# Optimization experiments

Measured on AMD Instinct MI355X. Metric: run time of the kernel, lower is better.

## Reference

```python
"""Two-layer hybrid bidirectional encoder trunk.

Layer i uses token mixer (i mod 2): layer 0 is dilated sliding-window attention
(LongNet-style mixture of dilations), layer 1 is grouped-query attention with 2-D
axial rotary over the token grid. Every layer also cross-attends (4 heads) into
256 memory tokens. One combined input projection feeds mixer heads, memory query
heads and a SiLU gate path; the concatenated head outputs are gated and passed
through one output projection, then added to the residual stream.

Inputs:  x (BATCH, SEQ, D_MODEL), mem (BATCH, 256, D_MODEL), plus weights.
Output:  (BATCH, SEQ, D_MODEL).
"""
import jax, jax.numpy as jnp
from jax import lax

D_MODEL = 1024
BATCH = 8
SEQ = 4096
DEPTH = 2

HEAD_DIM = 128
N_MEM_TOK = 256
MEM_HEADS = 4
MEM_W = MEM_HEADS * HEAD_DIM
A_GROUPS = ((128, 1), (512, 4), (2048, 16))
N_A_GROUPS = len(A_GROUPS)
A_HEADS = 8
A_W = A_HEADS * HEAD_DIM
B_Q_HEADS = 8
B_KV_HEADS = 2
B_GROUP = B_Q_HEADS // B_KV_HEADS
B_W = B_Q_HEADS * HEAD_DIM
B_KV_W = B_KV_HEADS * HEAD_DIM
MIX_W = A_W
BRANCH_W = MIX_W + MEM_W
IN_A = 3 * N_A_GROUPS * A_W + MEM_W + BRANCH_W
IN_B = B_W + 2 * B_KV_W + MEM_W + BRANCH_W
ROPE_THETA = 500000.0
ROT_DIM_A = HEAD_DIM // 4
AXIAL_THETA = 10000.0
GRID_W = 64
Q_BLOCK = 128
EPS = 1e-6
N_A = (DEPTH + 1) // 2
N_B = DEPTH // 2


def rmsnorm(x, g):
    xf = x.astype(jnp.float32)
    y = xf * lax.rsqrt(jnp.mean(xf * xf, axis=-1, keepdims=True) + EPS)
    return (y * g.astype(jnp.float32)).astype(x.dtype)


def rope_angles(pos, dim, theta):
    inv = theta ** (-jnp.arange(0, dim, 2, dtype=jnp.float32) / dim)
    return pos.astype(jnp.float32)[:, None] * inv[None, :]


def apply_rope(x, ang):
    half = ang.shape[-1]
    rd = 2 * half
    shape = (1, ang.shape[0]) + (1,) * (x.ndim - 3) + (half,)
    cos = jnp.cos(ang).reshape(shape)
    sin = jnp.sin(ang).reshape(shape)
    xf = x.astype(jnp.float32)
    x1 = xf[..., :half]
    x2 = xf[..., half:rd]
    out = jnp.concatenate([x1 * cos - x2 * sin, x2 * cos + x1 * sin, xf[..., rd:]], axis=-1)
    return out.astype(x.dtype)


def dilated_window_attention(q, k, v, window, dilation):
    '''q,k,v (B,S,H,E). Query t attends to t + j*dilation, |j| <= window/(2*dilation).
    Keys are gathered by stride (residue classes mod dilation), then banded blocks.
    Returns output (B,S,H,E) and log-sum-exp of scores (B,S,H).'''
    Bn, S, H, E = q.shape
    r = window // (2 * dilation)
    L = S // dilation
    nb = -(-L // r)
    Lp = nb * r

    def sub(a):
        return a.reshape(Bn, L, dilation, H, E).transpose(0, 2, 1, 3, 4)

    qb = jnp.pad(sub(q), ((0, 0), (0, 0), (0, Lp - L), (0, 0), (0, 0))).reshape(Bn, dilation, nb, r, H, E)

    def key_blocks(a):
        ap = jnp.pad(sub(a), ((0, 0), (0, 0), (r, Lp - L + r), (0, 0), (0, 0)))
        ap = ap.reshape(Bn, dilation, nb + 2, r, H, E)
        return jnp.concatenate([ap[:, :, :-2], ap[:, :, 1:-1], ap[:, :, 2:]], axis=3)

    kb = key_blocks(k)
    vb = key_blocks(v)
    qi = jnp.arange(nb)[:, None, None] * r + jnp.arange(r)[None, :, None]
    kj = (jnp.arange(nb)[:, None, None] - 1) * r + jnp.arange(3 * r)[None, None, :]
    valid = (jnp.abs(qi - kj) <= r) & (kj >= 0) & (kj < L)
    s = jnp.einsum('bdnqhe,bdnkhe->bdnhqk', qb, kb).astype(jnp.float32)
    s = jnp.where(valid[None, None, :, None], s, -jnp.inf)
    m = jnp.max(s, axis=-1, keepdims=True)
    p = jnp.exp(s - m)
    den = jnp.sum(p, axis=-1, keepdims=True)
    o = jnp.einsum('bdnhqk,bdnkhe->bdnqhe', (p / den).astype(v.dtype), vb)
    lse = (m + jnp.log(den))[..., 0]
    o = o.reshape(Bn, dilation, Lp, H, E)[:, :, :L].transpose(0, 2, 1, 3, 4).reshape(Bn, S, H, E)
    lse = lse.transpose(0, 1, 2, 4, 3).reshape(Bn, dilation, Lp, H)[:, :, :L]
    lse = lse.transpose(0, 2, 1, 3).reshape(Bn, S, H)
    return o, lse


def mixer_dilated(qkv, qn_g, kn_g, ang):
    Bn, S, _ = qkv.shape
    qkv = qkv.reshape(Bn, S, 3, N_A_GROUPS, A_HEADS, HEAD_DIM)
    q = rmsnorm(qkv[:, :, 0], qn_g[:, None, :])
    k = rmsnorm(qkv[:, :, 1], kn_g[:, None, :])
    v = qkv[:, :, 2]
    q = apply_rope(q, ang) * (HEAD_DIM ** -0.5)
    k = apply_rope(k, ang)
    outs, lses = [], []
    for g, (window, dilation) in enumerate(A_GROUPS):
        o_g, l_g = dilated_window_attention(q[:, :, g], k[:, :, g], v[:, :, g], window, dilation)
        outs.append(o_g)
        lses.append(l_g)
    o = jnp.stack(outs, axis=2)
    w = jax.nn.softmax(jnp.stack(lses, axis=2), axis=2)
    o = jnp.sum(w[..., None].astype(o.dtype) * o, axis=2)
    return o.reshape(Bn, S, A_W)


def mixer_axial_gqa(q, k, v, qn_g, kn_g, ang):
    Bn, S, _ = q.shape
    q = rmsnorm(q.reshape(Bn, S, B_Q_HEADS, HEAD_DIM), qn_g)
    k = rmsnorm(k.reshape(Bn, S, B_KV_HEADS, HEAD_DIM), kn_g)
    v = v.reshape(Bn, S, B_KV_HEADS, HEAD_DIM)
    q = apply_rope(q, ang) * (HEAD_DIM ** -0.5)
    k = apply_rope(k, ang)
    n_qb = S // Q_BLOCK
    qb = q.reshape(Bn, n_qb, Q_BLOCK, B_KV_HEADS, B_GROUP, HEAD_DIM).transpose(1, 0, 2, 3, 4, 5)

    def block(qi):
        s = jnp.einsum('bqhge,bshe->bhgqs', qi, k).astype(jnp.float32)
        p = jax.nn.softmax(s, axis=-1).astype(v.dtype)
        return jnp.einsum('bhgqs,bshe->bqhge', p, v)

    o = lax.map(block, qb)
    return o.transpose(1, 0, 2, 3, 4, 5).reshape(Bn, S, B_W)


def memory_attention(q_mem, mem_h, w_kv, qn_g, kn_g):
    Bn, S, _ = q_mem.shape
    N = mem_h.shape[1]
    q = rmsnorm(q_mem.reshape(Bn, S, MEM_HEADS, HEAD_DIM), qn_g) * (HEAD_DIM ** -0.5)
    kv = jnp.einsum('bnd,de->bne', mem_h, w_kv).reshape(Bn, N, 2, MEM_HEADS, HEAD_DIM)
    k = rmsnorm(kv[:, :, 0], kn_g)
    v = kv[:, :, 1]
    s = jnp.einsum('bqhe,bkhe->bhqk', q, k).astype(jnp.float32)
    p = jax.nn.softmax(s, axis=-1).astype(v.dtype)
    return jnp.einsum('bhqk,bkhe->bqhe', p, v).reshape(Bn, S, MEM_W)


def setup_inputs(seed: int = 0) -> dict:
    key = jax.random.key(seed)
    ks = jax.random.split(key, 16)
    nrm = jax.random.normal
    f32 = jnp.float32
    return {
        'x': nrm(ks[0], (BATCH, SEQ, D_MODEL), f32),
        'mem': nrm(ks[1], (BATCH, N_MEM_TOK, D_MODEL), f32),
        'norm_g': 1.0 + 0.01 * nrm(ks[2], (DEPTH, D_MODEL), f32),
        'mem_norm_g': 1.0 + 0.01 * nrm(ks[3], (DEPTH, D_MODEL), f32),
        'w_mem_kv': nrm(ks[4], (DEPTH, D_MODEL, 2 * MEM_W), f32) * D_MODEL ** -0.5,
        'mem_qn_g': 1.0 + 0.01 * nrm(ks[5], (DEPTH, HEAD_DIM), f32),
        'mem_kn_g': 1.0 + 0.01 * nrm(ks[6], (DEPTH, HEAD_DIM), f32),
        'w_out': nrm(ks[7], (DEPTH, BRANCH_W, D_MODEL), f32) * BRANCH_W ** -0.5,
        'w_in_a': nrm(ks[8], (N_A, D_MODEL, IN_A), f32) * D_MODEL ** -0.5,
        'qn_a': 1.0 + 0.01 * nrm(ks[9], (N_A, N_A_GROUPS, HEAD_DIM), f32),
        'kn_a': 1.0 + 0.01 * nrm(ks[10], (N_A, N_A_GROUPS, HEAD_DIM), f32),
        'w_in_b': nrm(ks[11], (N_B, D_MODEL, IN_B), f32) * D_MODEL ** -0.5,
        'qn_b': 1.0 + 0.01 * nrm(ks[12], (N_B, HEAD_DIM), f32),
        'kn_b': 1.0 + 0.01 * nrm(ks[13], (N_B, HEAD_DIM), f32),
    }


def reference(x, mem, norm_g, mem_norm_g, w_mem_kv, mem_qn_g, mem_kn_g, w_out,
              w_in_a, qn_a, kn_a, w_in_b, qn_b, kn_b):
    S = x.shape[1]
    ROWS = S // GRID_W
    pos = jnp.arange(S, dtype=jnp.int32)
    row = jnp.repeat(jnp.arange(ROWS, dtype=jnp.int32), GRID_W)
    col = jnp.tile(jnp.arange(GRID_W, dtype=jnp.int32), ROWS)
    ang_a = rope_angles(pos, ROT_DIM_A, ROPE_THETA)
    ang_b = jnp.concatenate([rope_angles(row, HEAD_DIM // 2, AXIAL_THETA),
                             rope_angles(col, HEAD_DIM // 2, AXIAL_THETA)], axis=-1)
    for i in range(DEPTH):
        h = rmsnorm(x, norm_g[i])
        mem_h = rmsnorm(mem, mem_norm_g[i])
        j = i // 2
        if i % 2 == 0:
            proj = jnp.einsum('bsd,de->bse', h, w_in_a[j])
            n_qkv = 3 * N_A_GROUPS * A_W
            qkv = proj[..., :n_qkv]
            q_mem = proj[..., n_qkv:n_qkv + MEM_W]
            gate = proj[..., n_qkv + MEM_W:]
            o_mix = mixer_dilated(qkv, qn_a[j], kn_a[j], ang_a)
        else:
            proj = jnp.einsum('bsd,de->bse', h, w_in_b[j])
            c1 = B_W
            c2 = c1 + B_KV_W
            c3 = c2 + B_KV_W
            c4 = c3 + MEM_W
            o_mix = mixer_axial_gqa(proj[..., :c1], proj[..., c1:c2], proj[..., c2:c3],
                                    qn_b[j], kn_b[j], ang_b)
            q_mem = proj[..., c3:c4]
            gate = proj[..., c4:]
        o_mem = memory_attention(q_mem, mem_h, w_mem_kv[i], mem_qn_g[i], mem_kn_g[i])
        y = jnp.concatenate([o_mix, o_mem], axis=-1) * jax.nn.silu(gate)
        x = x + jnp.einsum('bse,ed->bsd', y, w_out[i])
    return x
```

## Files before the change

kernel.hip:

```cpp
#include <hip/hip_runtime.h>
#include <hip/hip_cooperative_groups.h>
#include <cstdio>
#include <cstdint>
#include <cmath>
#include <cstddef>
namespace cg = cooperative_groups;

#define LAS __attribute__((address_space(3)))
typedef unsigned short bf16_t;
typedef short bf16x8 __attribute__((ext_vector_type(8)));
typedef short s16x4 __attribute__((ext_vector_type(4)));
typedef float f32x4 __attribute__((ext_vector_type(4)));
typedef float f32x2 __attribute__((ext_vector_type(2)));
typedef float f32x16 __attribute__((ext_vector_type(16)));
typedef unsigned u32x4 __attribute__((ext_vector_type(4)));

constexpr int BATCH = 8, SEQ = 4096, DM = 1024, NTOK = BATCH * SEQ;
constexpr int HD = 128, NMEM = 256;
constexpr int INA = 11264, INB = 3584, BRW = 1536;
constexpr int NCH = 2, CB = BATCH / NCH, CTOK = CB * SEQ;
constexpr float EPS = 1e-6f;
constexpr float SCALE = 0.088388347648318440f;

constexpr size_t MiB = 1u << 20;
// ... 53 lines not shown
#define PG8_LDA(dst, b, h) do { _Pragma("unroll") for (int m = 0; m < 4; ++m) _Pragma("unroll") for (int k = 0; k < 2; ++k) dst[m][k] = *(const LAS bf16x8*)(lds + PG8_SA(b, h) + aoff + m * 2048 + k * 1024); } while (0)
#define PG8_LDB(dst, b, h) do { _Pragma("unroll") for (int n = 0; n < 2; ++n) _Pragma("unroll") for (int k = 0; k < 2; ++k) dst[n][k] = *(const LAS bf16x8*)(lds + PG8_SB(b, h) + boff + n * 2048 + k * 1024); } while (0)
#define PG8_MMA(ai, bj, At, Bt) do { __builtin_amdgcn_s_setprio(1); _Pragma("unroll") for (int m = 0; m < 4; ++m) _Pragma("unroll") for (int n = 0; n < 2; ++n) _Pragma("unroll") for (int k = 0; k < 2; ++k) \
        acc[ai][bj][m][n] = __builtin_amdgcn_mfma_f32_16x16x32_bf16(Bt[n][k], At[m][k], acc[ai][bj][m][n], 0, 0, 0); __builtin_amdgcn_s_setprio(0); } while (0)
#define PG8_WAIT_V(n) asm volatile("s_waitcnt vmcnt(" #n ")" ::: "memory")
#define PG8_WAIT_L(n) asm volatile("s_waitcnt lgkmcnt(" #n ")" ::: "memory")
#define PG8_BAR __builtin_amdgcn_s_barrier()
#define PG8_SCHED __builtin_amdgcn_sched_barrier(0)
    Unit cur, nxt; int ui = 0;
    if (!S.next(0, cur)) return;
    f32x4 acc[2][2][4][2];
#pragma unroll
    for (int a = 0; a < 2; ++a)
#pragma unroll
        for (int b = 0; b < 2; ++b)
#pragma unroll
            for (int m = 0; m < 4; ++m)
#pragma unroll
                for (int n = 0; n < 2; ++n) acc[a][b][m][n] = (f32x4){0.f, 0.f, 0.f, 0.f};
    bf16x8 At[4][2], B0[2][2], B1[2][2];
    const char* cA = (const char*)g.A + (size_t)cur.pm * tstep; const char* cB = (const char*)g.Bt + (size_t)cur.pn * tstep;
    PG8_STAGE(PG8_SB(0, 0), cB, voffB); PG8_STAGE(PG8_SB(0, 1), cB + hstep, voffB); PG8_STAGE(PG8_SA(0, 0), cA, voffA); PG8_STAGE(PG8_SA(0, 1), cA + hstep, voffA);
    if (wr == 1) PG8_BAR;
    PG8_WAIT_V(2); PG8_BAR;
    PG8_STAGE(PG8_SB(1, 0), cB + kstep, voffB); PG8_STAGE(PG8_SA(1, 0), cA + kstep, voffA); PG8_STAGE(PG8_SB(1, 1), cB + hstep + kstep, voffB);
    PG8_WAIT_V(6); PG8_BAR;
    for (;;) {
        const bool has_next = S.next(ui + 1, nxt);
        const char* nA = has_next ? (const char*)g.A + (size_t)nxt.pm * tstep : cA; const char* nB = has_next ? (const char*)g.Bt + (size_t)nxt.pn * tstep : cB;
        for (int t = 0; t < nt; t += 2) {
            const bool last = (t == nt - 2);
            const char* a1 = cA + (size_t)(t + 1) * kstep;
            const char* a2 = last ? nA : cA + (size_t)(t + 2) * kstep; const char* b2 = last ? nB : cB + (size_t)(t + 2) * kstep;
            const char* a3 = a2 + kstep; const char* b3 = b2 + kstep;
            PG8_LDB(B0, 0, 0); PG8_LDB(B1, 0, 1); PG8_SCHED; PG8_LDA(At, 0, 0); PG8_STAGE(PG8_SA(1, 1), a1 + hstep, voffA);
            PG8_WAIT_V(8); PG8_WAIT_L(0); PG8_BAR; PG8_MMA(0, 0, At, B0); PG8_MMA(0, 1, At, B1); PG8_BAR; PG8_SCHED;
            PG8_LDA(At, 0, 1); PG8_STAGE(PG8_SB(0, 0), b2, voffB); PG8_STAGE(PG8_SB(0, 1), b2 + hstep, voffB); PG8_STAGE(PG8_SA(0, 0), a2, voffA);
            PG8_WAIT_V(8); PG8_WAIT_L(0); PG8_BAR; PG8_MMA(1, 0, At, B0); PG8_MMA(1, 1, At, B1); PG8_BAR; PG8_SCHED;
            PG8_LDB(B0, 1, 0); PG8_LDB(B1, 1, 1); PG8_SCHED; PG8_LDA(At, 1, 0); PG8_STAGE(PG8_SA(0, 1), a2 + hstep, voffA);
            PG8_WAIT_V(8); PG8_WAIT_L(0); PG8_BAR; PG8_MMA(0, 0, At, B0); PG8_MMA(0, 1, At, B1); PG8_BAR; PG8_SCHED;
            PG8_LDA(At, 1, 1); PG8_STAGE(PG8_SB(1, 0), b3, voffB); PG8_STAGE(PG8_SB(1, 1), b3 + hstep, voffB); PG8_STAGE(PG8_SA(1, 0), a3, voffA);
            PG8_WAIT_V(8); PG8_WAIT_L(0); PG8_BAR; PG8_MMA(1, 0, At, B0); PG8_MMA(1, 1, At, B1); PG8_BAR; PG8_SCHED;
        }
        if (wr == 0) PG8_BAR;
        E(acc, cur, wr, wc, fr, fq, (LAS float*)(lds + STAGE_BYTES));
        if (!has_next) break;
#pragma unroll
        for (int a = 0; a < 2; ++a)
#pragma unroll
            for (int b = 0; b < 2; ++b)
#pragma unroll
                for (int m = 0; m < 4; ++m)
#pragma unroll
                    for (int n = 0; n < 2; ++n) acc[a][b][m][n] = (f32x4){0.f, 0.f, 0.f, 0.f};
        cur = nxt; cA = nA; cB = nB; ++ui;
        if (wr == 1) PG8_BAR;
    }
    PG8_WAIT_V(0);
    PG8_BAR;
#undef PG8_SA
#undef PG8_SB
#undef PG8_STAGE
#undef PG8_LDA
#undef PG8_LDB
#undef PG8_MMA
#undef PG8_WAIT_V
#undef PG8_WAIT_L
#undef PG8_BAR
#undef PG8_SCHED
}
}

template <int KIND> struct EpiHead {
    bf16_t* R;
    const float* gq; const float* gk; const float* gm;
    const float* ss;
    const f32x2* tab;
    __device__ __forceinline__ void operator()(f32x4 (&acc)[2][2][4][2], const pg8::Unit& u, int wr, int wc, int fr, int fq, LAS float* xl) const {
        int ln_;
        { const int t_ = tid_now(wr * 4 + wc); fr = t_ & 15; fq = (t_ >> 4) & 3; ln_ = t_ & 63; }
        const int rloc = wr * 64 + fr;
        const int rbase = u.pm * 256 + rloc;
        const int pb = wc * 4 + fq;
        bool norm[2], rowmajor[2]; const float* g[2]; bf16_t* base[2]; int bs[2], gcol[2]; int rope = 0, dl = 0, sh = 12;
#pragma unroll
        for (int bj = 0; bj < 2; ++bj) {
            const int hd = u.pn * 2 + bj; norm[bj] = false; rowmajor[bj] = false; g[bj] = nullptr; base[bj] = R; bs[bj] = 0; gcol[bj] = 0;
            if (KIND == 0) {
                if (hd < 72) { const int tsel = hd / 24, gg = (hd >> 3) % 3, h = hd & 7; norm[bj] = tsel < 2; if (tsel < 2) rope = 1; g[bj] = (tsel == 0 ? gq : gk) + gg * 128;
                    dl = 2 * gg; bs[bj] = 3 * 3 * 8 * 4096; base[bj] = R + (R_QKV / 2) + (size_t)((tsel * 3 + gg) * 8 + h) * 4096 * 128; }
                else if (hd < 76) { norm[bj] = true; g[bj] = gm; bs[bj] = 4 * 4096; base[bj] = R + (R_QM0 / 2) + (size_t)(hd - 72) * 4096 * 128; }
                else { rowmajor[bj] = true; gcol[bj] = (hd - 76) * 128; base[bj] = R + (R_GATE0 / 2); }
            } else if (KIND == 2) {
                if (hd < 8) { norm[bj] = true; rope = 2; g[bj] = gq; bs[bj] = 8 * 4096; base[bj] = R + (R_Q1 / 2) + (size_t)hd * 4096 * 128; }
                else if (hd < 10) { norm[bj] = true; rope = 2; g[bj] = gk; bs[bj] = 2 * 4096; base[bj] = R + (R_K1 / 2) + (size_t)(hd - 8) * 4096 * 128; }
                else if (hd < 12) { bs[bj] = 2 * 4096; base[bj] = R + (R_V1 / 2) + (size_t)(hd - 10) * 4096 * 128; }
                else if (hd < 16) { norm[bj] = true; g[bj] = gm; bs[bj] = 4 * 4096; base[bj] = R + (R_QM1 / 2) + (size_t)(hd - 12) * 4096 * 128; }
                else { rowmajor[bj] = true; gcol[bj] = (hd - 16) * 128; base[bj] = R + (R_GATE1 / 2); }
            } else {
                const int layer = hd >> 3, tt = (hd >> 2) & 1, mh = hd & 3; norm[bj] = tt == 0; g[bj] = gk + layer * 128; sh = 8; bs[bj] = 4 * 256;
                base[bj] = R + (size_t)(((layer * 2 + tt) * 8) * 4 + mh) * 256 * 128;
            }
        }
        const bool anynorm = norm[0] || norm[1];
        if (anynorm) {
#pragma unroll
        for (int ai = 0; ai < 2; ++ai)
#pragma unroll
            for (int m = 0; m < 4; ++m)
#pragma unroll
                for (int bj = 0; bj < 2; ++bj) {
                    const f32x4 a = acc[ai][bj][m][0], b = acc[ai][bj][m][1];
                    float s = (a.x * a.x + a.y * a.y) + (a.z * a.z + a.w * a.w) + (b.x * b.x + b.y * b.y) + (b.z * b.z + b.w * b.w);
                    s += shfl_xor_l(s, 16, ln_); s += shfl_xor_l(s, 32, ln_);
                    if (fq == 0) xl[((ai * 128 + m * 16 + rloc) * 2 + bj) * 4 + wc] = s;
                }
        }
        const int np = (rope == 2) ? 64 : 16;
        const bool dorope = (rope == 2) || (rope == 1 && pb < 4);
        f32x4 tc0 = (f32x4){1.f, 0.f, 1.f, 0.f}, tc1 = tc0;
        if (dorope) { const f32x4* tp = as_global((const f32x4*)(tab + (size_t)(rbase & 4095) * np + 4 * pb)); tc0 = tp[0]; tc1 = tp[1]; }
        float fac[2][4][2];
#pragma unroll
        for (int ai = 0; ai < 2; ++ai)
#pragma unroll
            for (int m = 0; m < 4; ++m) {
                float r_ = 1.f;
                if (KIND == 2) { const f32x4 a = *(const f32x4*)(ss + (size_t)(rbase + ai * 128 + m * 16) * 4); r_ = rsqrtf(((a.x + a.y) + (a.z + a.w)) * (1.0f / 1024.0f) + EPS); }
                fac[ai][m][0] = r_; fac[ai][m][1] = r_;
            }
        if (anynorm) { asm volatile("s_waitcnt lgkmcnt(0)" ::: "memory"); __builtin_amdgcn_s_barrier(); asm volatile("" ::: "memory"); }
#pragma unroll
        for (int ai = 0; ai < 2; ++ai)
#pragma unroll
            for (int m = 0; m < 4; ++m)
#pragma unroll
                for (int bj = 0; bj < 2; ++bj)
                    if (norm[bj]) {
                        const f32x4 pp = *(const LAS f32x4*)(xl + ((ai * 128 + m * 16 + rloc) * 2 + bj) * 4);
                        const float r_ = fac[ai][m][bj];
                        fac[ai][m][bj] = r_ * rsqrtf(((pp.x + pp.y) + (pp.z + pp.w)) * (r_ * r_) * (1.0f / 128.0f) + EPS);
                    }
        int dlo = pb * 8, dhi = pb * 8 + 4;
        if (rope == 1 && pb < 4) { dlo = 4 * pb; dhi = 16 + 4 * pb; }
        if (rope == 2) { dlo = 4 * pb; dhi = 64 + 4 * pb; }
        f32x4 g0[2], g1[2];
#pragma unroll
        for (int bj = 0; bj < 2; ++bj) { g0[bj] = (f32x4){1.f, 1.f, 1.f, 1.f}; g1[bj] = g0[bj]; if (norm[bj]) { g0[bj] = *(const f32x4*)(g[bj] + dlo); g1[bj] = *(const f32x4*)(g[bj] + dhi); } }
#pragma unroll
        for (int ai = 0; ai < 2; ++ai)
#pragma unroll
            for (int m = 0; m < 4; ++m) {
                const int row = rbase + ai * 128 + m * 16, t = row & ((1 << sh) - 1);
                const f32x4 c01 = tc0, c23 = tc1;
                if (dorope && (ai * 4 + m) < 7) {
                    const int nrow = rbase + ((ai * 4 + m + 1) >> 2) * 128 + ((ai * 4 + m + 1) & 3) * 16;
                    const f32x4* tp = as_global((const f32x4*)(tab + (size_t)(nrow & 4095) * np + 4 * pb)); tc0 = tp[0]; tc1 = tp[1]; }
                const f32x4 cs = (f32x4){c01.x, c01.z, c23.x, c23.z}, sn = (f32x4){c01.y, c01.w, c23.y, c23.w};
                const int p = t;
#pragma unroll
                for (int bj = 0; bj < 2; ++bj) {
                    const float f = fac[ai][m][bj];
                    f32x4 v0 = acc[ai][bj][m][0] * f * g0[bj], v1 = acc[ai][bj][m][1] * f * g1[bj];
                    if (dorope) { const f32x4 o0 = v0 * cs - v1 * sn, o1 = v1 * cs + v0 * sn; v0 = o0; v1 = o1; }
                    u32x4 w; w.x = cvt_pk_bf16(v0[0], v0[1]); w.y = cvt_pk_bf16(v0[2], v0[3]); w.z = cvt_pk_bf16(v1[0], v1[1]); w.w = cvt_pk_bf16(v1[2], v1[3]);
                    bf16_t* dst;
                    if (rowmajor[bj]) dst = base[bj] + (size_t)row * BRW + gcol[bj] + pb * 8;
                    else dst = base[bj] + ((size_t)(row >> sh) * bs[bj] + p) * 128 + pb * 8;
                    *(u32x4*)dst = w;
                }
                asm volatile("" ::: "memory");
            }
    }
};

struct EpiPlain {
    bf16_t* O; int ldc;
    __device__ __forceinline__ void operator()(f32x4 (&acc)[2][2][4][2], const pg8::Unit& u, int wr, int wc, int fr, int fq, LAS float* xl) const {
        { const int t_ = tid_now(wr * 4 + wc); fr = t_ & 15; fq = (t_ >> 4) & 3; }
        const int rbase = u.pm * 256 + wr * 64 + fr, cbase = u.pn * 256 + wc * 32 + 8 * fq;
#pragma unroll
        for (int ai = 0; ai < 2; ++ai)
#pragma unroll
            for (int m = 0; m < 4; ++m)
#pragma unroll
                for (int bj = 0; bj < 2; ++bj) { const f32x4 v0 = acc[ai][bj][m][0], v1 = acc[ai][bj][m][1];
                    u32x4 w; w.x = cvt_pk_bf16(v0[0], v0[1]); w.y = cvt_pk_bf16(v0[2], v0[3]); w.z = cvt_pk_bf16(v1[0], v1[1]); w.w = cvt_pk_bf16(v1[2], v1[3]);
                    *(u32x4*)(O + (size_t)(rbase + ai * 128 + m * 16) * ldc + cbase + bj * 128) = w; }
    }
};
template <bool FIRST> struct EpiRes {
    const float* xi; float* xo; bf16_t* A1; float* ss;
    __device__ __forceinline__ void operator()(f32x4 (&acc)[2][2][4][2], const pg8::Unit& u, int wr, int wc, int fr, int fq, LAS float* xl) const {
        int ln_;
        { const int t_ = tid_now(wr * 4 + wc); fr = t_ & 15; fq = (t_ >> 4) & 3; ln_ = t_ & 63; }
        const int rbase = u.pm * 256 + wr * 64 + fr, cbase = u.pn * 256 + wc * 32 + 8 * fq;
#pragma unroll
        for (int ai = 0; ai < 2; ++ai)
#pragma unroll
            for (int m = 0; m < 4; ++m) {
                const int row = rbase + ai * 128 + m * 16; float s = 0.f;
#pragma unroll
                for (int bj = 0; bj < 2; ++bj) {
                    const size_t off = (size_t)row * DM + cbase + bj * 128;
                    const f32x4 xa = *(const f32x4*)(xi + off), xb = *(const f32x4*)(xi + off + 4);
                    const f32x4 v0 = acc[ai][bj][m][0] + xa, v1 = acc[ai][bj][m][1] + xb;
                    *(f32x4*)(xo + off) = v0; *(f32x4*)(xo + off + 4) = v1;
                    if (FIRST) {
                        u32x4 w; w.x = cvt_pk_bf16(v0[0], v0[1]); w.y = cvt_pk_bf16(v0[2], v0[3]); w.z = cvt_pk_bf16(v1[0], v1[1]); w.w = cvt_pk_bf16(v1[2], v1[3]);
                        *(u32x4*)(A1 + off) = w;
                        s += (v0.x * v0.x + v0.y * v0.y) + (v0.z * v0.z + v0.w * v0.w) + (v1.x * v1.x + v1.y * v1.y) + (v1.z * v1.z + v1.w * v1.w);
                    }
                }
                if (FIRST) { s += shfl_xor_l(s, 16, ln_); s += shfl_xor_l(s, 32, ln_); if (fq == 0) xl[(ai * 128 + m * 16 + wr * 64 + fr) * 4 + wc] = s; }
                asm volatile("" ::: "memory");
            }
        if (FIRST) {
            asm volatile("s_waitcnt lgkmcnt(0)" ::: "memory"); __builtin_amdgcn_s_barrier(); asm volatile("" ::: "memory");
            if (wc == 0 && fq == 0) {
#pragma unroll
                for (int ai = 0; ai < 2; ++ai)
#pragma unroll
                    for (int m = 0; m < 4; ++m) { const f32x4 pp = *(const LAS f32x4*)(xl + (ai * 128 + m * 16 + wr * 64 + fr) * 4);
                        ss[(size_t)(rbase + ai * 128 + m * 16) * 4 + u.pn] = (pp.x + pp.y) + (pp.z + pp.w); }
            }
        }
    }
};

namespace att {
constexpr int D = 128, NW = 8, QBLK = 32, KVBLK = 64;
constexpr float THR = 8.f;
#ifndef ATT_SDEPTH
#define ATT_SDEPTH 2
#endif
constexpr int SDEPTH = ATT_SDEPTH;
constexpr size_t SHM_V = KVBLK * D * 2, SHM_K = KVBLK * D * 2, SHM_ATTN = 2 * SHM_V + 2 * SHM_K + NW * 64 * 4;
#define KSWZ(row, colB) ((row) * 256 + ((colB) ^ (((row) & 7) << 4)))
#define SBAR() __builtin_amdgcn_sched_barrier(0)
__device__ __forceinline__ int crow(int r, int hi) { return (r & 3) + 8 * (r >> 2) + 4 * hi; }
__device__ __forceinline__ unsigned cvtpk(float lo, float hi) { unsigned r; asm volatile("v_cvt_pk_bf16_f32 %0, %1, %2" : "=v"(r) : "v"(lo), "v"(hi)); return r; }
__device__ __forceinline__ void band_mask(f32x16& p0, f32x16& p1, int base) {
#pragma unroll
    for (int r = 0; r < 16; ++r) { const int c = (r & 3) + 8 * (r >> 2);
        if ((unsigned)(base + c + 64) > 128u) p0[r] = -INFINITY;
        if ((unsigned)(base + c + 32 + 64) > 128u) p1[r] = -INFINITY; }
}
__device__ __forceinline__ void partialSM(f32x16& p0, f32x16& p1, float& m_reg, float& mn, float& alpha) {
    constexpr float C = SCALE * 1.4426950408889634f;
    float pmax = p0[0];
#pragma unroll
    for (int r = 1; r < 16; ++r) pmax = fmaxf(pmax, p0[r]);
#pragma unroll
    for (int r = 0; r < 16; ++r) pmax = fmaxf(pmax, p1[r]);
    { auto rr = __builtin_amdgcn_permlane32_swap(__float_as_uint(pmax), __float_as_uint(pmax), false, false);
      pmax = fmaxf(__uint_as_float(rr[0]), __uint_as_float(rr[1])); }
    if (__builtin_expect(__all(pmax - m_reg <= THR / SCALE), 1)) { mn = m_reg; alpha = 1.f; }
    else { mn = fmaxf(m_reg, pmax); alpha = __builtin_amdgcn_exp2f((m_reg - mn) * C); m_reg = mn; }
    float mnC = -mn * C;
#pragma unroll
    for (int r = 0; r < 16; ++r) p0[r] = fmaf(p0[r], C, mnC);
#pragma unroll
    for (int r = 0; r < 16; ++r) p1[r] = fmaf(p1[r], C, mnC);
#pragma unroll
    for (int r = 0; r < 16; ++r) p0[r] = __builtin_amdgcn_exp2f(p0[r]);
}
__device__ __forceinline__ void finishSM(f32x16& p0, f32x16& p1, float alpha, float& l_reg, bf16x8& pa0, bf16x8& pa1, bf16x8& pa2, bf16x8& pa3) {
#pragma unroll
    for (int r = 0; r < 16; ++r) p1[r] = __builtin_amdgcn_exp2f(p1[r]);
    float ps = 0;
#pragma unroll
    for (int r = 0; r < 16; ++r) ps += p0[r];
#pragma unroll
    for (int r = 0; r < 16; ++r) ps += p1[r];
    { auto rr = __builtin_amdgcn_permlane32_swap(__float_as_uint(ps), __float_as_uint(ps), false, false);
      ps = __uint_as_float(rr[0]) + __uint_as_float(rr[1]); }
    l_reg = l_reg * alpha + ps;
#define PK4(P, BASE, OUT) do { unsigned a0 = cvtpk(P[BASE + 0], P[BASE + 1]), a1 = cvtpk(P[BASE + 2], P[BASE + 3]);   \
    unsigned b0 = cvtpk(P[BASE + 4], P[BASE + 5]), b1 = cvtpk(P[BASE + 6], P[BASE + 7]);                              \
    auto r0 = __builtin_amdgcn_permlane32_swap(a0, b0, false, false); auto r1 = __builtin_amdgcn_permlane32_swap(a1, b1, false, false); \
    u32x4 w = {r0[0], r1[0], r0[1], r1[1]}; OUT = *reinterpret_cast<bf16x8*>(&w); } while (0)
    PK4(p0, 0, pa0); PK4(p0, 8, pa1); PK4(p1, 0, pa2); PK4(p1, 8, pa3);
#undef PK4
}
__device__ __forceinline__ void qkt(f32x16& p0, f32x16& p1, const bf16_t* Ks, const bf16x8* qr, int r32, int hi) {
    p0 = f32x16{}; p1 = f32x16{};
#pragma unroll
    for (int d0 = 0; d0 < 8; ++d0) { int cb = (d0 * 16 + hi * 8) * 2;
        bf16x8 b0 = *reinterpret_cast<const bf16x8*>((const char*)Ks + KSWZ(r32, cb));
        bf16x8 b1 = *reinterpret_cast<const bf16x8*>((const char*)Ks + KSWZ(32 + r32, cb));
        p0 = __builtin_amdgcn_mfma_f32_32x32x16_bf16(b0, qr[d0], p0, 0, 0, 0);
        p1 = __builtin_amdgcn_mfma_f32_32x32x16_bf16(b1, qr[d0], p1, 0, 0, 0); }
}
__device__ __forceinline__ int v_st(int k, int c) { const int kk = (k & ~0xC) | ((k & 4) << 1) | ((k & 8) >> 1); return ((kk >> 3) * 4 + (c >> 5)) * 512 + ((kk & 7) * 32 + (c & 31)) * 2; }
__device__ __forceinline__ int v_rd_base(int lane) { return ((lane & 3) << 3) | (((lane >> 2) & 3) << 6) | (((lane >> 4) & 1) << 5) | (((lane >> 5) & 1) << 8); }
constexpr int v_rd_off(int d0, int ks, int half) { return d0 * 512 + ks * 4096 + half * 2048; }
template <int OFF> __device__ __forceinline__ s16x4 tr_read(int vb) {
    s16x4 r; asm volatile("ds_read_b64_tr_b16 %0, %1 offset:%2" : "=&v"(r) : "v"(vb), "i"(OFF) : "memory"); return r;
}
template <int D0> __device__ __forceinline__ void pv_one(f32x16& od, int vb, bf16x8 pa0, bf16x8 pa1, bf16x8 pa2, bf16x8 pa3) {
    const s16x4 l0 = tr_read<v_rd_off(D0, 0, 0)>(vb), h0 = tr_read<v_rd_off(D0, 0, 1)>(vb), l1 = tr_read<v_rd_off(D0, 1, 0)>(vb), h1 = tr_read<v_rd_off(D0, 1, 1)>(vb);
    const s16x4 l2 = tr_read<v_rd_off(D0, 2, 0)>(vb), h2 = tr_read<v_rd_off(D0, 2, 1)>(vb), l3 = tr_read<v_rd_off(D0, 3, 0)>(vb), h3 = tr_read<v_rd_off(D0, 3, 1)>(vb);
    asm volatile("s_waitcnt lgkmcnt(0)" ::: "memory"); SBAR();
#define PK(L, H) (bf16x8){L[0], L[1], L[2], L[3], H[0], H[1], H[2], H[3]}
    od = __builtin_amdgcn_mfma_f32_32x32x16_bf16(pa0, PK(l0, h0), od, 0, 0, 0);
    od = __builtin_amdgcn_mfma_f32_32x32x16_bf16(pa1, PK(l1, h1), od, 0, 0, 0);
    od = __builtin_amdgcn_mfma_f32_32x32x16_bf16(pa2, PK(l2, h2), od, 0, 0, 0);
    od = __builtin_amdgcn_mfma_f32_32x32x16_bf16(pa3, PK(l3, h3), od, 0, 0, 0);
#undef PK
}
__device__ __forceinline__ void pv_d0(f32x16* o, int vb, bf16x8 pa0, bf16x8 pa1, bf16x8 pa2, bf16x8 pa3) {
    pv_one<0>(o[0], vb, pa0, pa1, pa2, pa3); pv_one<1>(o[1], vb, pa0, pa1, pa2, pa3); pv_one<2>(o[2], vb, pa0, pa1, pa2, pa3); pv_one<3>(o[3], vb, pa0, pa1, pa2, pa3);
}

constexpr int STG_ROW = 136;
constexpr int STG_WAVE = 32 * STG_ROW * 2;
__device__ __forceinline__ void stage_o(const f32x16* o, const float* rli, bf16_t* stg, int r32, int hi) {
#pragma unroll
    for (int r = 0; r < 16; ++r) { const int orow = crow(r, hi);
#pragma unroll
        for (int d0 = 0; d0 < 4; ++d0) stg[orow * STG_ROW + d0 * 32 + r32] = (bf16_t)f2bf(o[d0][r] * rli[r]); }
    asm volatile("s_waitcnt lgkmcnt(0)" ::: "memory");
}
struct EpiDil {
    bf16_t* O; float* lse; int RS;
    __device__ __forceinline__ void operator()(const f32x16* o, const float* rli, float l_reg, float m_reg, int wid, int lane, bf16_t* stg) const {
        asm volatile("" : "+v"(lane)); __builtin_assume(lane >= 0 && lane < 64);
        const int r32 = lane & 31, hi = lane >> 5;
        stage_o(o, rli, stg, r32, hi);
        bf16_t* Ow = O + (size_t)(wid * QBLK) * RS;
#pragma unroll
        for (int i = 0; i < 8; ++i) { const int row = i * 4 + (lane >> 4), ch = lane & 15;
            const u32x4 v = *(const u32x4*)(stg + row * STG_ROW + ch * 8); *(u32x4*)(Ow + (size_t)row * RS + ch * 8) = v; }
        if (hi == 0) lse[(wid * QBLK + r32) * (RS >> 7)] = SCALE * m_reg + __logf(l_reg);
    }
};
struct EpiGate {
    bf16_t* Y; const bf16_t* G;
    __device__ __forceinline__ void operator()(const f32x16* o, const float* rli, float l_reg, float m_reg, int wid, int lane, bf16_t* stg) const {
        asm volatile("" : "+v"(lane)); __builtin_assume(lane >= 0 && lane < 64);
        const int r32 = lane & 31, hi = lane >> 5;
        stage_o(o, rli, stg, r32, hi);
#pragma unroll
        for (int i = 0; i < 8; ++i) { const int row = i * 4 + (lane >> 4), ch = lane & 15; const size_t idx = (size_t)(wid * QBLK + row) * BRW + ch * 8;
            const bf16x8 gv = *(const bf16x8*)(G + idx); const bf16x8 ov = *(const bf16x8*)(stg + row * STG_ROW + ch * 8);
            float rr[8];
#pragma unroll
            for (int e = 0; e < 8; ++e) rr[e] = bf2f((unsigned short)ov[e]) * silu(bf2f((unsigned short)gv[e]));
            u32x4 w; w.x = pk2(rr[0], rr[1]); w.y = pk2(rr[2], rr[3]); w.z = pk2(rr[4], rr[5]); w.w = pk2(rr[6], rr[7]);
            *(u32x4*)(Y + idx) = w; }
    }
};

__device__ __forceinline__ void glds16s(unsigned voff, const void* sbase, unsigned lds_dst) { unsigned keep;
    asm volatile("s_mov_b32 %0, m0\n\ts_mov_b32 m0, %3\n\ts_nop 0\n\tglobal_load_lds_dwordx4 %1, %2\n\ts_mov_b32 m0, %0" : "=&s"(keep) : "v"(voff), "s"(sbase), "s"(lds_dst) : "memory"); }

template <bool MASK, class Epi>
__device__ __forceinline__ void attn_unit(const int tid, const bf16_t* Qb, const bf16_t* Kh, const bf16_t* Vh, int NT, int dq, char* lds, const Epi& E, const int rs_arg = D) {
    const int RS = MASK ? rs_arg : D;
    const int wid = __builtin_amdgcn_readfirstlane(tid >> 6), lane = tid & 63, r32 = lane & 31, hi = lane >> 5;
    constexpr int NSLOT = 4;
    bf16_t* V_lds = (bf16_t*)lds; bf16_t* K_lds = (bf16_t*)(lds + NSLOT * SHM_V);
    float* ws = (float*)(lds + NSLOT * SHM_V + NSLOT * SHM_K) + wid * 64; float* li_l = ws; float* al_l = ws + 32;
    float m_reg = -1e30f, l_reg = 0; f32x16 o[4] = {}; bf16x8 qr[8];
    const bf16_t* Qw = Qb + (long)(wid * QBLK + r32) * RS + hi * 8;
#pragma unroll
    for (int d0 = 0; d0 < 8; ++d0) qr[d0] = *reinterpret_cast<const bf16x8*>(Qw + d0 * 16);
    const int vb0 = (int)(uintptr_t)V_lds + v_rd_base(lane);
    const int mb0 = dq + 4 * hi - (wid * QBLK + r32);
    unsigned kof[2], vof[2];
#pragma unroll
    for (int i = 0; i < 2; ++i) { const int p = wid * 2 + i;
        const int krow = p * 4 + (lane >> 4), kc = (lane & 15) ^ (krow & 7); kof[i] = (unsigned)(krow * RS * 2 + kc * 16);
        const int sub = p * 2 + (lane >> 5), kk = (sub >> 2) * 8 + ((lane & 31) >> 2), k = (kk & ~0xC) | ((kk & 4) << 1) | ((kk & 8) >> 1), c = (sub & 3) * 32 + 8 * (lane & 3);
        vof[i] = (unsigned)(k * RS * 2 + c * 2); }
    const unsigned ldsV = (unsigned)(uintptr_t)V_lds + (unsigned)wid * 2048u, ldsK = (unsigned)(uintptr_t)K_lds + (unsigned)wid * 2048u;
#define DMA_TILE(t, slot) do { const char* kt_ = (const char*)(Kh + (long)(t) * KVBLK * RS); const char* vt_ = (const char*)(Vh + (long)(t) * KVBLK * RS); \
    const unsigned so_ = (unsigned)(slot) * (unsigned)SHM_V; \
    glds16s(kof[0], kt_, (unsigned)__builtin_amdgcn_readfirstlane(ldsK + so_)); glds16s(kof[1], kt_, (unsigned)__builtin_amdgcn_readfirstlane(ldsK + so_ + 1024u)); \
    glds16s(vof[0], vt_, (unsigned)__builtin_amdgcn_readfirstlane(ldsV + so_)); glds16s(vof[1], vt_, (unsigned)__builtin_amdgcn_readfirstlane(ldsV + so_ + 1024u)); } while (0)
#define WAIT_BAR(N) do { asm volatile("s_waitcnt vmcnt(" #N ")" ::: "memory"); __syncthreads(); } while (0)
#define RESC(a) do { if (__any((a) < 1.f)) { if (hi == 0) al_l[r32] = (a); asm volatile("s_waitcnt lgkmcnt(0)" ::: "memory"); \
    _Pragma("unroll") for (int d = 0; d < 4; ++d) _Pragma("unroll") for (int r = 0; r < 16; ++r) o[d][r] *= al_l[crow(r, hi)]; } } while (0)
#define MSK(P0, P1, t) do { if (MASK) band_mask(P0, P1, mb0 + (t) * KVBLK); } while (0)
    f32x16 pA0, pA1, pB0, pB1; float mnA, mnB, alA, alB; bf16x8 pa0, pa1, pa2, pa3;
    const int widu = wid;
    if (widu >= 4) __builtin_amdgcn_s_setprio(1);
#define ACT(t) (!MASK || ((dq + (t) * KVBLK + 127 >= widu * QBLK) && (dq + (t) * KVBLK <= widu * QBLK + 95)))
    bool aA, aB;
    DMA_TILE(0, 0); DMA_TILE(1, 1); DMA_TILE(2, 2);
    WAIT_BAR(8);
    aA = ACT(0);
    if (aA) { qkt(pA0, pA1, K_lds, qr, r32, hi); MSK(pA0, pA1, 0); partialSM(pA0, pA1, m_reg, mnA, alA); } else alA = 1.f;
    RESC(alA);
    WAIT_BAR(4);
    int sc_ = 1, sp_ = 0, sn_ = 2, sf_ = 3;
#define STEP(PC0, PC1, PP0, PP1, aC, aP, alC, alP, mnC, t) do { \
        const bool more_ = (t) + 2 < NT; if (more_) DMA_TILE((t) + 2, sf_); \
        aC = ACT(t); \
        SBAR(); if (aC) { qkt(PC0, PC1, (bf16_t*)((char*)K_lds + sc_ * SHM_K), qr, r32, hi); MSK(PC0, PC1, t); } \
        if (aP) finishSM(PP0, PP1, alP, l_reg, pa0, pa1, pa2, pa3); SBAR(); \
        if (aP) pv_d0(o, vb0 + sp_ * (int)SHM_V, pa0, pa1, pa2, pa3); \
        if (aC) partialSM(PC0, PC1, m_reg, mnC, alC); else alC = 1.f; \
        RESC(alC); \
        if (more_) { WAIT_BAR(4); } else { WAIT_BAR(0); }           \
        { const int t_ = sp_; sp_ = sc_; sc_ = sn_; sn_ = sf_; sf_ = t_; } } while (0)
    int j = 1;
    for (; j + 1 < NT; j += 2) {
        STEP(pB0, pB1, pA0, pA1, aB, aA, alB, alA, mnB, j);
        STEP(pA0, pA1, pB0, pB1, aA, aB, alA, alB, mnA, j + 1);
    }
    aB = ACT(NT - 1);
    SBAR(); if (aB) { qkt(pB0, pB1, (bf16_t*)((char*)K_lds + sc_ * SHM_K), qr, r32, hi); MSK(pB0, pB1, NT - 1); }
    if (aA) finishSM(pA0, pA1, alA, l_reg, pa0, pa1, pa2, pa3); SBAR();
    if (aA) pv_d0(o, vb0 + sp_ * (int)SHM_V, pa0, pa1, pa2, pa3);
    if (aB) partialSM(pB0, pB1, m_reg, mnB, alB); else alB = 1.f;
    RESC(alB);
    if (aB) { finishSM(pB0, pB1, alB, l_reg, pa0, pa1, pa2, pa3); SBAR();
        pv_d0(o, vb0 + sc_ * (int)SHM_V, pa0, pa1, pa2, pa3); }
#undef ACT
#undef STEP
    if (hi == 0) li_l[r32] = l_reg; asm volatile("s_waitcnt lgkmcnt(0)" ::: "memory");
    float rli[16];
#pragma unroll
    for (int r = 0; r < 16; ++r) rli[r] = __builtin_amdgcn_rcpf(li_l[crow(r, hi)]);
    __builtin_amdgcn_s_setprio(0);
    __syncthreads();
    E(o, rli, l_reg, m_reg, wid, lane, (bf16_t*)(lds + wid * STG_WAVE));
    __syncthreads();
#undef DMA_TILE
#undef WAIT_BAR
#undef RESC
#undef MSK
}
}

#define XB_TMO      128
#define XB_XCNT(j)  (256  + 64 * (j))
#define XB_XSUB(j)  (1280 + 64 * (j))
#define XB_XGEN(j)  (2304 + 64 * (j))
#define XB_TOP      3328
#define XB_TOPGEN   3392
#define XCD_BAR_WORDS 3456
#define XB_SPIN_CAP (1u << 18)
__device__ __forceinline__ unsigned xb_ld(unsigned* p)              { return __hip_atomic_load(p, __ATOMIC_RELAXED, __HIP_MEMORY_SCOPE_AGENT); }
__device__ __forceinline__ unsigned xb_add(unsigned* p, unsigned v) { return __hip_atomic_fetch_add(p, v, __ATOMIC_RELAXED, __HIP_MEMORY_SCOPE_AGENT); }
__device__ __forceinline__ unsigned xb_xcc_id() { return (unsigned)__builtin_amdgcn_s_getreg((3 << 11) | 20) & 0xFu; }
#define XB_SPIN(cond, bar) do { unsigned _sp = 0; while (cond) { __builtin_amdgcn_s_sleep(1); \
    if ((++_sp & 255u) == 0u) { if (xb_ld(&(bar)[XB_TMO])) break; if (_sp > XB_SPIN_CAP) { atomicAdd(&(bar)[XB_TMO], 1u); break; } } } } while (0)
struct XcdBarrier { unsigned* bar; unsigned x; volatile LAS unsigned* st; };
__device__ __forceinline__ XcdBarrier xcd_barrier_post(unsigned* bar, volatile LAS unsigned* st) {
    XcdBarrier b; b.bar = bar; b.x = xb_xcc_id(); b.st = st;
    if (threadIdx.x == 0) (void)xb_add(&bar[XB_XCNT(b.x)], 1u);
    return b;
}
__device__ __forceinline__ void xcd_barrier_complete(unsigned* bar, unsigned x, unsigned& nloc, unsigned& nx) {
    const unsigned G = gridDim.x * gridDim.y * gridDim.z;
    unsigned sum, cnt, mine, sp = 0u;
    for (;;) {
        sum = 0u; cnt = 0u; mine = 0u;
#pragma unroll
        for (unsigned j = 0; j < 16; ++j) { const unsigned c = xb_ld(&bar[XB_XCNT(j)]); sum += c; cnt += (c > 0u) ? 1u : 0u; mine = (j == x) ? c : mine; }
        if (sum == G) break;
        __builtin_amdgcn_s_sleep(1);
        if ((++sp & 255u) == 0u) { if (xb_ld(&bar[XB_TMO])) break; if (sp > XB_SPIN_CAP) { atomicAdd(&bar[XB_TMO], 1u); break; } }
    }
    nloc = mine > 0u ? mine : 1u; nx = cnt > 0u ? cnt : 1u;
}
__device__ __forceinline__ void xcd_barrier(const XcdBarrier& b, const int wave_s) {
    asm volatile("s_waitcnt vmcnt(0)" ::: "memory");
    __syncthreads();
    if (tid_now(wave_s) == 0) {
        unsigned* bar = b.bar;
        __builtin_amdgcn_s_waitcnt(0);
        unsigned nloc = b.st[0], nx = b.st[1];
        if (nloc == 0u) { xcd_barrier_complete(bar, b.x, nloc, nx); b.st[0] = nloc; b.st[1] = nx; }
        const unsigned old = xb_add(&bar[XB_XSUB(b.x)], 1u);
        const unsigned gen = old / nloc;
        if (old + 1u == (gen + 1u) * nloc) {
            __builtin_amdgcn_fence(__ATOMIC_RELEASE, "agent");
            asm volatile("s_waitcnt vmcnt(0)" ::: "memory");
            const unsigned og = xb_add(&bar[XB_TOP], 1u);
            const unsigned tg = og / nx;
            if (og + 1u == (tg + 1u) * nx) xb_add(&bar[XB_TOPGEN], 1u);
            else XB_SPIN(xb_ld(&bar[XB_TOPGEN]) == tg, bar);
            __builtin_amdgcn_fence(__ATOMIC_ACQUIRE, "agent");
            xb_add(&bar[XB_XGEN(b.x)], 1u);
            asm volatile("s_waitcnt vmcnt(0)" ::: "memory");
        } else {
            XB_SPIN(xb_ld(&bar[XB_XGEN(b.x)]) == gen, bar);
            __builtin_amdgcn_fence(__ATOMIC_ACQUIRE, "agent");
            asm volatile("s_waitcnt vmcnt(0)" ::: "memory");
        }
    }
    __syncthreads();
}

__device__ __forceinline__ float wave_sum(float v, int lane) {
#pragma unroll
// ... 329 lines not shown
```

Baseline: 2.439 ms.

## Fold softmax scale into Q projection and max subtraction into QK^T accumulator

```diff
diff --git a/kernel.hip b/kernel.hip
--- a/kernel.hip
+++ b/kernel.hip
@@ -159,10 +159,11 @@
         const int rloc = wr * 64 + fr;
         const int rbase = u.pm * 256 + rloc;
         const int pb = wc * 4 + fq;
-        bool norm[2], rowmajor[2]; const float* g[2]; bf16_t* base[2]; int bs[2], gcol[2]; int rope = 0, dl = 0, sh = 12;
+        bool norm[2], rowmajor[2], qsc[2]; const float* g[2]; bf16_t* base[2]; int bs[2], gcol[2]; int rope = 0, dl = 0, sh = 12;
 #pragma unroll
         for (int bj = 0; bj < 2; ++bj) {
             const int hd = u.pn * 2 + bj; norm[bj] = false; rowmajor[bj] = false; g[bj] = nullptr; base[bj] = R; bs[bj] = 0; gcol[bj] = 0;
+            qsc[bj] = (KIND == 0) ? (hd < 24 || (hd >= 72 && hd < 76)) : (KIND == 2) ? (hd < 8 || (hd >= 12 && hd < 16)) : false;
             if (KIND == 0) {
                 if (hd < 72) { const int tsel = hd / 24, gg = (hd >> 3) % 3, h = hd & 7; norm[bj] = tsel < 2; if (tsel < 2) rope = 1; g[bj] = (tsel == 0 ? gq : gk) + gg * 128;
                     dl = 2 * gg; bs[bj] = 3 * 3 * 8 * 4096; base[bj] = R + (R_QKV / 2) + (size_t)((tsel * 3 + gg) * 8 + h) * 4096 * 128; }
@@ -237,7 +238,7 @@
                 const int p = t;
 #pragma unroll
                 for (int bj = 0; bj < 2; ++bj) {
-                    const float f = fac[ai][m][bj];
+                    const float f = qsc[bj] ? fac[ai][m][bj] * (SCALE * 1.4426950408889634f) : fac[ai][m][bj];
                     f32x4 v0 = acc[ai][bj][m][0] * f * g0[bj], v1 = acc[ai][bj][m][1] * f * g1[bj];
                     if (dorope) { const f32x4 o0 = v0 * cs - v1 * sn, o1 = v1 * cs + v0 * sn; v0 = o0; v1 = o1; }
                     u32x4 w; w.x = cvt_pk_bf16(v0[0], v0[1]); w.y = cvt_pk_bf16(v0[2], v0[3]); w.z = cvt_pk_bf16(v1[0], v1[1]); w.w = cvt_pk_bf16(v1[2], v1[3]);
@@ -323,8 +324,8 @@
         if ((unsigned)(base + c + 64) > 128u) p0[r] = -INFINITY;
         if ((unsigned)(base + c + 32 + 64) > 128u) p1[r] = -INFINITY; }
 }
-__device__ __forceinline__ void partialSM(f32x16& p0, f32x16& p1, float& m_reg, float& mn, float& alpha) {
-    constexpr float C = SCALE * 1.4426950408889634f;
+__device__ __forceinline__ void partialSM(f32x16& p0, f32x16& p1, float& mhat, f32x16& negm, float& alpha) {
+    constexpr float THR2 = THR * 1.4426950408889634f;
     float pmax = p0[0];
 #pragma unroll
     for (int r = 1; r < 16; ++r) pmax = fmaxf(pmax, p0[r]);
@@ -332,13 +333,12 @@
     for (int r = 0; r < 16; ++r) pmax = fmaxf(pmax, p1[r]);
     { auto rr = __builtin_amdgcn_permlane32_swap(__float_as_uint(pmax), __float_as_uint(pmax), false, false);
       pmax = fmaxf(__uint_as_float(rr[0]), __uint_as_float(rr[1])); }
-    if (__builtin_expect(__all(pmax - m_reg <= THR / SCALE), 1)) { mn = m_reg; alpha = 1.f; }
-    else { mn = fmaxf(m_reg, pmax); alpha = __builtin_amdgcn_exp2f((m_reg - mn) * C); m_reg = mn; }
-    float mnC = -mn * C;
-#pragma unroll
-    for (int r = 0; r < 16; ++r) p0[r] = fmaf(p0[r], C, mnC);
-#pragma unroll
-    for (int r = 0; r < 16; ++r) p1[r] = fmaf(p1[r], C, mnC);
+    if (__builtin_expect(__all(pmax <= THR2), 1)) { alpha = 1.f; }
+    else { const float dl = fmaxf(pmax, 0.f); mhat += dl; alpha = __builtin_amdgcn_exp2f(-dl);
+#pragma unroll
+        for (int r = 0; r < 16; ++r) { p0[r] -= dl; p1[r] -= dl; }
+#pragma unroll
+        for (int r = 0; r < 16; ++r) negm[r] = -mhat; }
 #pragma unroll
     for (int r = 0; r < 16; ++r) p0[r] = __builtin_amdgcn_exp2f(p0[r]);
 }
@@ -360,14 +360,13 @@
     PK4(p0, 0, pa0); PK4(p0, 8, pa1); PK4(p1, 0, pa2); PK4(p1, 8, pa3);
 #undef PK4
 }
-__device__ __forceinline__ void qkt(f32x16& p0, f32x16& p1, const bf16_t* Ks, const bf16x8* qr, int r32, int hi) {
-    p0 = f32x16{}; p1 = f32x16{};
+__device__ __forceinline__ void qkt(f32x16& p0, f32x16& p1, const bf16_t* Ks, const bf16x8* qr, const f32x16& negm, int r32, int hi) {
 #pragma unroll
     for (int d0 = 0; d0 < 8; ++d0) { int cb = (d0 * 16 + hi * 8) * 2;
         bf16x8 b0 = *reinterpret_cast<const bf16x8*>((const char*)Ks + KSWZ(r32, cb));
         bf16x8 b1 = *reinterpret_cast<const bf16x8*>((const char*)Ks + KSWZ(32 + r32, cb));
-        p0 = __builtin_amdgcn_mfma_f32_32x32x16_bf16(b0, qr[d0], p0, 0, 0, 0);
-        p1 = __builtin_amdgcn_mfma_f32_32x32x16_bf16(b1, qr[d0], p1, 0, 0, 0); }
+        if (d0 == 0) { p0 = __builtin_amdgcn_mfma_f32_32x32x16_bf16(b0, qr[0], negm, 0, 0, 0); p1 = __builtin_amdgcn_mfma_f32_32x32x16_bf16(b1, qr[0], negm, 0, 0, 0); }
+        else { p0 = __builtin_amdgcn_mfma_f32_32x32x16_bf16(b0, qr[d0], p0, 0, 0, 0); p1 = __builtin_amdgcn_mfma_f32_32x32x16_bf16(b1, qr[d0], p1, 0, 0, 0); } }
 }
 __device__ __forceinline__ int v_st(int k, int c) { const int kk = (k & ~0xC) | ((k & 4) << 1) | ((k & 8) >> 1); return ((kk >> 3) * 4 + (c >> 5)) * 512 + ((kk & 7) * 32 + (c & 31)) * 2; }
 __device__ __forceinline__ int v_rd_base(int lane) { return ((lane & 3) << 3) | (((lane >> 2) & 3) << 6) | (((lane >> 4) & 1) << 5) | (((lane >> 5) & 1) << 8); }
@@ -409,7 +408,7 @@
 #pragma unroll
         for (int i = 0; i < 8; ++i) { const int row = i * 4 + (lane >> 4), ch = lane & 15;
             const u32x4 v = *(const u32x4*)(stg + row * STG_ROW + ch * 8); *(u32x4*)(Ow + (size_t)row * RS + ch * 8) = v; }
-        if (hi == 0) lse[(wid * QBLK + r32) * (RS >> 7)] = SCALE * m_reg + __logf(l_reg);
+        if (hi == 0) lse[(wid * QBLK + r32) * (RS >> 7)] = (m_reg + __log2f(l_reg)) * 0.6931471805599453f;
     }
 };
 struct EpiGate {
@@ -439,7 +438,8 @@
     constexpr int NSLOT = 4;
     bf16_t* V_lds = (bf16_t*)lds; bf16_t* K_lds = (bf16_t*)(lds + NSLOT * SHM_V);
     float* ws = (float*)(lds + NSLOT * SHM_V + NSLOT * SHM_K) + wid * 64; float* li_l = ws; float* al_l = ws + 32;
-    float m_reg = -1e30f, l_reg = 0; f32x16 o[4] = {}; bf16x8 qr[8];
+    float m_reg = 0.f, l_reg = 0; f32x16 o[4] = {}; bf16x8 qr[8];
+    f32x16 negm = f32x16{};
     const bf16_t* Qw = Qb + (long)(wid * QBLK + r32) * RS + hi * 8;
 #pragma unroll
     for (int d0 = 0; d0 < 8; ++d0) qr[d0] = *reinterpret_cast<const bf16x8*>(Qw + d0 * 16);
@@ -468,17 +468,17 @@
     DMA_TILE(0, 0); DMA_TILE(1, 1); DMA_TILE(2, 2);
     WAIT_BAR(8);
     aA = ACT(0);
-    if (aA) { qkt(pA0, pA1, K_lds, qr, r32, hi); MSK(pA0, pA1, 0); partialSM(pA0, pA1, m_reg, mnA, alA); } else alA = 1.f;
+    if (aA) { qkt(pA0, pA1, K_lds, qr, negm, r32, hi); MSK(pA0, pA1, 0); partialSM(pA0, pA1, m_reg, negm, alA); } else alA = 1.f;
     RESC(alA);
     WAIT_BAR(4);
     int sc_ = 1, sp_ = 0, sn_ = 2, sf_ = 3;
 #define STEP(PC0, PC1, PP0, PP1, aC, aP, alC, alP, mnC, t) do { \
         const bool more_ = (t) + 2 < NT; if (more_) DMA_TILE((t) + 2, sf_); \
         aC = ACT(t); \
-        SBAR(); if (aC) { qkt(PC0, PC1, (bf16_t*)((char*)K_lds + sc_ * SHM_K), qr, r32, hi); MSK(PC0, PC1, t); } \
+        SBAR(); if (aC) { qkt(PC0, PC1, (bf16_t*)((char*)K_lds + sc_ * SHM_K), qr, negm, r32, hi); MSK(PC0, PC1, t); } \
         if (aP) finishSM(PP0, PP1, alP, l_reg, pa0, pa1, pa2, pa3); SBAR(); \
         if (aP) pv_d0(o, vb0 + sp_ * (int)SHM_V, pa0, pa1, pa2, pa3); \
-        if (aC) partialSM(PC0, PC1, m_reg, mnC, alC); else alC = 1.f; \
+        if (aC) partialSM(PC0, PC1, m_reg, negm, alC); else alC = 1.f; \
         RESC(alC); \
         if (more_) { WAIT_BAR(4); } else { WAIT_BAR(0); }           \
         { const int t_ = sp_; sp_ = sc_; sc_ = sn_; sn_ = sf_; sf_ = t_; } } while (0)
@@ -488,10 +488,10 @@
         STEP(pA0, pA1, pB0, pB1, aA, aB, alA, alB, mnA, j + 1);
     }
     aB = ACT(NT - 1);
-    SBAR(); if (aB) { qkt(pB0, pB1, (bf16_t*)((char*)K_lds + sc_ * SHM_K), qr, r32, hi); MSK(pB0, pB1, NT - 1); }
+    SBAR(); if (aB) { qkt(pB0, pB1, (bf16_t*)((char*)K_lds + sc_ * SHM_K), qr, negm, r32, hi); MSK(pB0, pB1, NT - 1); }
     if (aA) finishSM(pA0, pA1, alA, l_reg, pa0, pa1, pa2, pa3); SBAR();
     if (aA) pv_d0(o, vb0 + sp_ * (int)SHM_V, pa0, pa1, pa2, pa3);
-    if (aB) partialSM(pB0, pB1, m_reg, mnB, alB); else alB = 1.f;
+    if (aB) partialSM(pB0, pB1, m_reg, negm, alB); else alB = 1.f;
     RESC(alB);
     if (aB) { finishSM(pB0, pB1, alB, l_reg, pa0, pa1, pa2, pa3); SBAR();
         pv_d0(o, vb0 + sc_ * (int)SHM_V, pa0, pa1, pa2, pa3); }
```

Result: no change. 2.394 ms (-1.9%).
